# Optimization experiments

Measured on AMD Instinct MI355X. Metric: run time of the kernel, lower is better.

Reference implementation:

```python
"""Hybrid decoder trunk: DEPTH layers, each a single pre-RMSNorm mixer sub-layer with
parallel head groups (Hymba-style).

One combined input projection produces [u_ssm | gate_ssm | q | k | v | gate_ret].
Head group A is an S5-style complex-diagonal state-space layer (16-channel groups,
each driving a 64-dim complex state, ZOH discretisation, associative scan, Re(C s)+D u,
then GELU + sigmoid-GLU). Head group B is RetNet retention in chunkwise-recurrent form
(rotary positions, multi-scale per-head decay, per-head RMS group norm). Each branch
is rescaled by a learned vector and multiplied by its own SiLU gate, the branch outputs
are concatenated over head groups and mapped back by one output projection, then added
to the residual stream. A final RMSNorm follows the last layer.

Inputs:  x (BATCH, SEQ, D_MODEL) float32 plus per-layer stacked parameters.
Output:  (BATCH, SEQ, D_MODEL).
"""
import math
import jax, jax.numpy as jnp
from jax import lax

D_MODEL = 4096
BATCH = 4
SEQ = 2048
DEPTH = 2

D_SSM = D_MODEL // 2
D_RET = D_MODEL // 2
D_MIX = D_SSM + D_RET
SSM_GROUP = 16
N_SSM_GROUPS = D_SSM // SSM_GROUP
SSM_STATE = 64
RET_HEADS = 8
RET_HEAD_DIM = D_RET // RET_HEADS
RET_CHUNK = 128
ROPE_BASE = 10000.0
EPS = 1e-6
DT_MIN = 0.001
DT_MAX = 0.1
D_IN_PROJ = 2 * D_SSM + 4 * D_RET


def rmsnorm(x, w):
    xf = x.astype(jnp.float32)
    y = xf * lax.rsqrt(jnp.mean(xf * xf, axis=-1, keepdims=True) + EPS)
    return (y * w.astype(jnp.float32)).astype(x.dtype)


def s5_mixer(u, lam_re, lam_im, b_re, b_im, c_re, c_im, d_skip, log_dt, w_glu, b_glu):
    """u: (B, L, D_SSM) -> (B, L, D_SSM), causal complex-diagonal SSM + GLU."""
    f32 = jnp.float32
    bsz, seq, _ = u.shape
    ug = u.astype(f32).reshape(bsz, seq, N_SSM_GROUPS, SSM_GROUP)
    lr = lam_re.astype(f32)
    li = lam_im.astype(f32)
    dt = jnp.exp(log_dt.astype(f32))[:, None]
    mag = jnp.exp(lr * dt)
    ab_re = mag * jnp.cos(li * dt)
    ab_im = mag * jnp.sin(li * dt)
    num_re = ab_re - 1.0
    num_im = ab_im
    den = lr * lr + li * li
    co_re = (num_re * lr + num_im * li) / den
    co_im = (num_im * lr - num_re * li) / den
    br = b_re.astype(f32)
    bi = b_im.astype(f32)
    bb_re = co_re[..., None] * br - co_im[..., None] * bi
    bb_im = co_re[..., None] * bi + co_im[..., None] * br
    bu_re = jnp.einsum('blgh,gnh->blgn', ug, bb_re)
    bu_im = jnp.einsum('blgh,gnh->blgn', ug, bb_im)
    a_re = jnp.broadcast_to(ab_re, (1, seq) + ab_re.shape)
    a_im = jnp.broadcast_to(ab_im, (1, seq) + ab_im.shape)

    def combine(e1, e2):
        a1r, a1i, b1r, b1i = e1
        a2r, a2i, b2r, b2i = e2
        return (a2r * a1r - a2i * a1i,
                a2r * a1i + a2i * a1r,
                a2r * b1r - a2i * b1i + b2r,
                a2r * b1i + a2i * b1r + b2i)

    _, _, s_re, s_im = lax.associative_scan(combine, (a_re, a_im, bu_re, bu_im), axis=1)
    y = (jnp.einsum('blgn,ghn->blgh', s_re, c_re.astype(f32))
         - jnp.einsum('blgn,ghn->blgh', s_im, c_im.astype(f32))
         + d_skip.astype(f32).reshape(N_SSM_GROUPS, SSM_GROUP) * ug)
    y = jax.nn.gelu(y.reshape(bsz, seq, D_SSM))
    y = y * jax.nn.sigmoid(y @ w_glu.astype(f32) + b_glu.astype(f32))
    return y


def rope(t, cos, sin):
    half = t.shape[-1] // 2
    t1, t2 = t[..., :half], t[..., half:]
    return jnp.concatenate([t1 * cos - t2 * sin, t2 * cos + t1 * sin], axis=-1)


def retention_mixer(q, k, v):
    """q,k,v: (B, L, D_RET) -> (B, L, D_RET), chunkwise-recurrent retention."""
    f32 = jnp.float32
    bsz, seq, _ = q.shape
    nc = seq // RET_CHUNK

    def heads(t):
        return t.astype(f32).reshape(bsz, seq, RET_HEADS, RET_HEAD_DIM).transpose(0, 2, 1, 3)

    q, k, v = heads(q), heads(k), heads(v)
    pos = jnp.arange(seq, dtype=f32)
    inv_freq = ROPE_BASE ** (-jnp.arange(0, RET_HEAD_DIM, 2, dtype=f32) / RET_HEAD_DIM)
    ang = pos[:, None] * inv_freq[None, :]
    cos, sin = jnp.cos(ang), jnp.sin(ang)
    q = rope(q, cos, sin)
    k = rope(k, cos, sin) * (RET_HEAD_DIM ** -0.5)
    log_gamma = jnp.log1p(-jnp.power(2.0, -5.0 - jnp.arange(RET_HEADS, dtype=f32)))

    qc = q.reshape(bsz, RET_HEADS, nc, RET_CHUNK, RET_HEAD_DIM)
    kc = k.reshape(bsz, RET_HEADS, nc, RET_CHUNK, RET_HEAD_DIM)
    vc = v.reshape(bsz, RET_HEADS, nc, RET_CHUNK, RET_HEAD_DIM)
    idx = jnp.arange(RET_CHUNK, dtype=f32)
    rel = idx[:, None] - idx[None, :]
    causal = rel >= 0
    decay_in = jnp.where(causal[None],
                         jnp.exp(jnp.where(causal, rel, 0.0)[None] * log_gamma[:, None, None]),
                         0.0)
    scores = jnp.einsum('bhnid,bhnjd->bhnij', qc, kc) * decay_in[None, :, None]
    out_intra = jnp.einsum('bhnij,bhnje->bhnie', scores, vc)
    zeta = jnp.exp((RET_CHUNK - 1.0 - idx)[None, :] * log_gamma[:, None])
    u_chunk = jnp.einsum('bhnjd,bhnje,hj->bhnde', kc, vc, zeta)
    gamma_c = jnp.exp(RET_CHUNK * log_gamma)

    def step(r, u_i):
        return r * gamma_c[None, :, None, None] + u_i, r

    r0 = jnp.zeros((bsz, RET_HEADS, RET_HEAD_DIM, RET_HEAD_DIM), f32)
    _, r_prev = lax.scan(step, r0, jnp.moveaxis(u_chunk, 2, 0))
    xi = jnp.exp((idx + 1.0)[None, :] * log_gamma[:, None])
    out_cross = jnp.einsum('bhnid,nbhde->bhnie', qc, r_prev) * xi[None, :, None, :, None]
    out = (out_intra + out_cross).reshape(bsz, RET_HEADS, seq, RET_HEAD_DIM)
    out = out * lax.rsqrt(jnp.mean(out * out, axis=-1, keepdims=True) + EPS)
    return out.transpose(0, 2, 1, 3).reshape(bsz, seq, D_RET)


def hybrid_layer(x, norm_w, w_in, lam_re, lam_im, b_re, b_im, c_re, c_im, d_skip,
                 log_dt, w_glu, b_glu, ssm_norm_w, ret_norm_w, w_out):
    f32 = jnp.float32
    h = rmsnorm(x, norm_w)
    proj = h @ w_in
    o1 = D_SSM
    o2 = o1 + D_SSM
    o3 = o2 + D_RET
    o4 = o3 + D_RET
    o5 = o4 + D_RET
    u, g_ssm, q, k, v, g_ret = (proj[..., :o1], proj[..., o1:o2], proj[..., o2:o3],
                                proj[..., o3:o4], proj[..., o4:o5], proj[..., o5:])
    y_ssm = s5_mixer(u, lam_re, lam_im, b_re, b_im, c_re, c_im, d_skip, log_dt, w_glu, b_glu)
    y_ssm = rmsnorm(y_ssm, ssm_norm_w) * jax.nn.silu(g_ssm.astype(f32))
    y_ret = retention_mixer(q, k, v) * ret_norm_w.astype(f32) * jax.nn.silu(g_ret.astype(f32))
    y = jnp.concatenate([y_ssm, y_ret], axis=-1).astype(x.dtype)
    return x + y @ w_out


def setup_inputs(seed: int = 0) -> dict:
    key = jax.random.key(seed)
    ks = jax.random.split(key, 20)
    f32 = jnp.float32
    G, N, H = N_SSM_GROUPS, SSM_STATE, SSM_GROUP
    x = jax.random.normal(ks[0], (BATCH, SEQ, D_MODEL), f32)
    norm_w = 1.0 + 0.02 * jax.random.normal(ks[1], (DEPTH, D_MODEL), f32)
    w_in = jax.random.normal(ks[2], (DEPTH, D_MODEL, D_IN_PROJ), f32) * (D_MODEL ** -0.5)
    ssm_lambda_re = -0.5 + 0.01 * jax.random.normal(ks[3], (DEPTH, G, N), f32)
    ssm_lambda_im = (jnp.pi * jnp.arange(N, dtype=f32))[None, None, :] \
        + 0.01 * jax.random.normal(ks[4], (DEPTH, G, N), f32)
    ssm_b_re = jax.random.normal(ks[5], (DEPTH, G, N, H), f32) * ((2.0 * H) ** -0.5)
    ssm_b_im = jax.random.normal(ks[6], (DEPTH, G, N, H), f32) * ((2.0 * H) ** -0.5)
    ssm_c_re = jax.random.normal(ks[7], (DEPTH, G, H, N), f32) * (0.5 ** 0.5)
    ssm_c_im = jax.random.normal(ks[8], (DEPTH, G, H, N), f32) * (0.5 ** 0.5)
    ssm_d = jax.random.normal(ks[9], (DEPTH, D_SSM), f32)
    ssm_log_dt = jax.random.uniform(ks[10], (DEPTH, G), f32,
                                    minval=math.log(DT_MIN), maxval=math.log(DT_MAX))
    ssm_w_glu = jax.random.normal(ks[11], (DEPTH, D_SSM, D_SSM), f32) * (D_SSM ** -0.5)
    ssm_b_glu = 0.01 * jax.random.normal(ks[12], (DEPTH, D_SSM), f32)
    ssm_norm_w = 1.0 + 0.02 * jax.random.normal(ks[13], (DEPTH, D_SSM), f32)
    ret_norm_w = 1.0 + 0.02 * jax.random.normal(ks[14], (DEPTH, D_RET), f32)
    w_out = jax.random.normal(ks[15], (DEPTH, D_MIX, D_MODEL), f32) * (D_MIX ** -0.5)
    final_norm_w = 1.0 + 0.02 * jax.random.normal(ks[16], (D_MODEL,), f32)
    return {"x": x, "norm_w": norm_w, "w_in": w_in,
            "ssm_lambda_re": ssm_lambda_re, "ssm_lambda_im": ssm_lambda_im,
            "ssm_b_re": ssm_b_re, "ssm_b_im": ssm_b_im,
            "ssm_c_re": ssm_c_re, "ssm_c_im": ssm_c_im,
            "ssm_d": ssm_d, "ssm_log_dt": ssm_log_dt,
            "ssm_w_glu": ssm_w_glu, "ssm_b_glu": ssm_b_glu,
            "ssm_norm_w": ssm_norm_w, "ret_norm_w": ret_norm_w,
            "w_out": w_out, "final_norm_w": final_norm_w}


def reference(x, norm_w, w_in, ssm_lambda_re, ssm_lambda_im, ssm_b_re, ssm_b_im,
              ssm_c_re, ssm_c_im, ssm_d, ssm_log_dt, ssm_w_glu, ssm_b_glu,
              ssm_norm_w, ret_norm_w, w_out, final_norm_w):
    h = x
    for layer in range(DEPTH):
        h = hybrid_layer(h, norm_w[layer], w_in[layer],
                         ssm_lambda_re[layer], ssm_lambda_im[layer],
                         ssm_b_re[layer], ssm_b_im[layer],
                         ssm_c_re[layer], ssm_c_im[layer],
                         ssm_d[layer], ssm_log_dt[layer],
                         ssm_w_glu[layer], ssm_b_glu[layer],
                         ssm_norm_w[layer], ret_norm_w[layer], w_out[layer])
    return rmsnorm(h, final_norm_w)
```

## Files before the change

kernel.hip:

```cpp
#include <hip/hip_runtime.h>
#include <hip/hip_cooperative_groups.h>
#include <cstdio>
#include <cstdint>
namespace cg = cooperative_groups;

#ifndef FAST_SSM
#define FAST_SSM 1
#endif
#ifndef FAST_RET
#define FAST_RET 1
#endif

#ifndef ONE_LAUNCH
#define ONE_LAUNCH 1
#endif

#define LAS __attribute__((address_space(3)))
typedef unsigned short bf16_t;
typedef short bf16x8 __attribute__((ext_vector_type(8)));
typedef float f32x4 __attribute__((ext_vector_type(4)));
typedef float f32x2 __attribute__((ext_vector_type(2)));
typedef unsigned u32x4 __attribute__((ext_vector_type(4)));
typedef unsigned u32x2 __attribute__((ext_vector_type(2)));

constexpr int BATCH = 4, SEQ = 2048, DM = 4096, DEPTH = 2, DS = 2048, DR = 2048, NG = 128, SG = 16, NST = 64, RH = 8, RD = 256;
constexpr int NPROJ = 12288, MTOK = BATCH * SEQ;
constexpr float EPS = 1e-6f;
constexpr int TCH = 16;
constexpr int A2LD = 384;

constexpr size_t MiB = 1u << 20;
constexpr size_t WS_CTL = 0;
constexpr size_t WS_WTIN = 16 * MiB;
constexpr size_t WS_WTGLU = 208 * MiB;
constexpr size_t WS_WTOUT = 224 * MiB;
constexpr size_t WS_BT2 = 288 * MiB;
constexpr size_t WS_PM = 336 * MiB;
constexpr size_t WS_A16 = 368 * MiB;
constexpr size_t WS_ROPE = 369 * MiB;
constexpr size_t WS_SSQX = 371 * MiB;
constexpr size_t WS_SSQ2 = 373 * MiB;
constexpr size_t WS_XB = 384 * MiB;
constexpr size_t WS_X1 = 448 * MiB;
constexpr size_t WS_A2U = 576 * MiB;
constexpr size_t WS_GS = 624 * MiB, WS_Q = 656 * MiB, WS_K = 688 * MiB, WS_VT = 720 * MiB, WS_GR = 752 * MiB, WS_YG = 784 * MiB;
constexpr size_t WS_YCAT = 816 * MiB;
constexpr size_t WS_END = 880 * MiB;

constexpr int RING_BYTES = 131072;
constexpr int STASH_OFF = 155648;
constexpr int LDS_BYTES = 163840 - 4096;

__device__ __forceinline__ unsigned f2bf(float f) { unsigned u = __builtin_bit_cast(unsigned, f); return (u + 0x7fffu + ((u >> 16) & 1u)) >> 16; }
__device__ __forceinline__ unsigned pk2(float lo, float hi) { return f2bf(lo) | (f2bf(hi) << 16); }
__device__ __forceinline__ float bf2f(unsigned v) { return __builtin_bit_cast(float, v << 16); }
__device__ __forceinline__ unsigned cvt_pk_bf16(float lo, float hi) { unsigned r; asm volatile("v_cvt_pk_bf16_f32 %0, %1, %2" : "=v"(r) : "v"(lo), "v"(hi)); return r; }
__device__ __forceinline__ float silu_f(float x) { return x * __builtin_amdgcn_rcpf(1.f + __expf(-x)); }
__device__ __forceinline__ float sigmoid_f(float x) { return __builtin_amdgcn_rcpf(1.f + __expf(-x)); }
__device__ __forceinline__ float gelu_tanh_f(float x) {
    const float z = 0.7978845608028654f * (x + 0.044715f * x * x * x);
    const float th = 1.f - 2.f * __builtin_amdgcn_rcpf(1.f + __expf(2.f * z));
    return 0.5f * x * (1.f + th);
}
template <int X> __device__ __forceinline__ float xor_add(float v) {
    if constexpr (X == 32) { const unsigned u = __builtin_bit_cast(unsigned, v); auto r = __builtin_amdgcn_permlane32_swap(u, u, false, false);
        return __builtin_bit_cast(float, (unsigned)r[0]) + __builtin_bit_cast(float, (unsigned)r[1]); }
    else return v + __builtin_bit_cast(float, __builtin_amdgcn_ds_swizzle(__builtin_bit_cast(int, v), (X << 10) | 0x1f));
}
__device__ __forceinline__ float wave_sum(float v) {
    v = xor_add<1>(v); v = xor_add<2>(v); v = xor_add<4>(v); v = xor_add<8>(v); v = xor_add<16>(v); v = xor_add<32>(v);
    return v;
}
__device__ __forceinline__ void cis_d(double ph, float& c, float& s) {
    const double rv = ph * 0.15915494309189535;
    const float r = (float)(rv - __builtin_rint(rv));
    c = __builtin_amdgcn_cosf(r); s = __builtin_amdgcn_sinf(r);
}
#define LDS_WAIT() asm volatile("s_waitcnt lgkmcnt(0)" ::: "memory")
#define VM_WAIT() asm volatile("s_waitcnt vmcnt(0)" ::: "memory")

namespace pg8 {
constexpr int BM = 256, BK = 64, HALF = 128, HTB = HALF * BK * 2, STAGE_BYTES = 8 * HTB, NXCD = 8, WGM = 8;
__host__ __device__ __forceinline__ int lds_byte(int r, int c) { const int st = (r >> 4) * 2 + (c >> 5), rr = r & 15, cc = c & 31, ob = rr * 64 + cc * 2; return st * 1024 + (ob ^ (((ob >> 9) & 1) << 5)); }
__host__ __device__ __forceinline__ void stage_rc(int b, int& R, int& C) { const int st = b / 1024, sb = b % 1024, swz = sb ^ (((sb >> 9) & 1) << 5); R = (st >> 1) * 16 + swz / 64; C = (st & 1) * 32 + (swz % 64) / 2; }
__host__ __device__ __forceinline__ int perm32(int rho) { const int n = rho >> 4, i = rho & 15; return 8 * (i >> 2) + 4 * n + (i & 3); }

struct Unit { int pm, pn; };
struct Gemm { const bf16_t* A; const bf16_t* Bt; int K, lda, ldb, kmid; };

struct StaticOrder {
    int nM, nN, nwg, G, c;
    __host__ __device__ void init(int M, int N, int G_, int c_) { nM = M / BM; nN = N / BM; nwg = nM * nN; G = G_; c = c_; }
    __host__ __device__ bool next(int i, Unit& u) const {
        const long L = (long)i * G + c; if (L >= nwg) return false;
        int wgid = (int)L; { const int q = nwg / NXCD, r = nwg % NXCD, xcd = wgid % NXCD, off = wgid / NXCD; wgid = (xcd < r ? xcd * (q + 1) : r * (q + 1) + (xcd - r) * q) + off; }
        const int nig = WGM * nN, gid = wgid / nig, fm = gid * WGM, gsz = (nM - fm) < WGM ? (nM - fm) : WGM;
        u.pm = fm + ((wgid % nig) % gsz); u.pn = (wgid % nig) / gsz; return true;
    }
};
struct OneUnit {
    int pm, pn;
    __device__ __forceinline__ bool next(int i, Unit& u) const { if (i) return false; u.pm = pm; u.pn = pn; return true; }
};

template <class Epi, class Sched, bool ALIGN_EPI, bool SP2>
__device__ __forceinline__ void gemm_phase(LAS unsigned char* lds, const Gemm g, const Sched& S, const Epi& E, int tid_in) {
    int tid_ = tid_in; asm volatile("" : "+v"(tid_));
    const int tid = tid_, wid = __builtin_amdgcn_readfirstlane(tid >> 6), lane = tid & 63, wr = wid >> 2, wc = wid & 3, fr = lane & 15, fq = lane >> 4;
    const int K = g.K, nt = K / BK;
    unsigned voffA[2], voffB[2];
#pragma unroll
    for (int i = 0; i < 2; ++i) { int R, C; stage_rc(tid * 16 + i * 8192, R, C); const int Rb = Epi::PERM ? ((R & ~31) + perm32(R & 31)) : R;
        voffA[i] = (unsigned)(R * g.lda + C) * 2u; voffB[i] = (unsigned)(Rb * g.ldb + C) * 2u; }
    const size_t kstep = (size_t)(BK * 2);
    const size_t hstepA = (size_t)HALF * g.lda * 2, hstepB = (size_t)HALF * g.ldb * 2;
    const size_t tstepA = 2 * hstepA, tstepB = 2 * hstepB;
    const unsigned ldsw = (unsigned)wid * 1024u;
    const int aoff = lds_byte(wr * 64 + fr, fq * 8), boff = lds_byte(wc * 32 + fr, fq * 8);
#define PG8_SA(b, h) (((b) * 2 + (h)) * HTB)
#define PG8_SB(b, h) ((4 + (b) * 2 + (h)) * HTB)
#define PG8_STAGE(bufoff, gbase, voff) do { _Pragma("unroll") for (int _i = 0; _i < 2; ++_i) \
        __builtin_amdgcn_global_load_lds((const unsigned*)((const char*)(gbase) + (voff)[_i]), (LAS unsigned*)(lds + (bufoff) + ldsw + _i * 8192), 16, 0, 0); } while (0)
#define PG8_LDA(dst, b, h) do { _Pragma("unroll") for (int m = 0; m < 4; ++m) _Pragma("unroll") for (int k = 0; k < 2; ++k) dst[m][k] = *(const LAS bf16x8*)(lds + PG8_SA(b, h) + aoff + m * 2048 + k * 1024); } while (0)
#define PG8_LDB(dst, b, h) do { _Pragma("unroll") for (int n = 0; n < 2; ++n) _Pragma("unroll") for (int k = 0; k < 2; ++k) dst[n][k] = *(const LAS bf16x8*)(lds + PG8_SB(b, h) + boff + n * 2048 + k * 1024); } while (0)
#define PG8_MMA(ai, bj, At, Bt) do { __builtin_amdgcn_s_setprio(1); _Pragma("unroll") for (int m = 0; m < 4; ++m) _Pragma("unroll") for (int n = 0; n < 2; ++n) _Pragma("unroll") for (int k = 0; k < 2; ++k) \
        acc[ai][bj][m][n] = __builtin_amdgcn_mfma_f32_16x16x32_bf16(Bt[n][k], At[m][k], acc[ai][bj][m][n], 0, 0, 0); __builtin_amdgcn_s_setprio(0); } while (0)
#define PG8_WAIT_V(n) asm volatile("s_waitcnt vmcnt(" #n ")" ::: "memory")
#define PG8_WAIT_L(n) asm volatile("s_waitcnt lgkmcnt(" #n ")" ::: "memory")
#define PG8_BAR __builtin_amdgcn_s_barrier()
#define PG8_SCHED __builtin_amdgcn_sched_barrier(0)
    Unit cur, nxt; int ui = 0;
    if (!S.next(0, cur)) return;
    f32x4 acc[2][2][4][2];
#pragma unroll
    for (int a = 0; a < 2; ++a)
#pragma unroll
        for (int b = 0; b < 2; ++b)
#pragma unroll
            for (int m = 0; m < 4; ++m)
#pragma unroll
                for (int n = 0; n < 2; ++n) acc[a][b][m][n] = (f32x4){0.f, 0.f, 0.f, 0.f};
    bf16x8 At[4][2], B0[2][2], B1[2][2];
    const char* cA = (const char*)g.A + (size_t)cur.pm * tstepA; const char* cB = (const char*)g.Bt + (size_t)cur.pn * tstepB;
    if constexpr (SP2) {
        PG8_STAGE(PG8_SB(0, 0), cB, voffB); PG8_STAGE(PG8_SB(0, 1), cB + hstepB, voffB); PG8_STAGE(PG8_SA(0, 0), cA, voffA); PG8_STAGE(PG8_SA(0, 1), cA + hstepA, voffA);
        if (wr == 1) PG8_BAR;
        PG8_WAIT_V(2); PG8_BAR;
        PG8_STAGE(PG8_SB(1, 0), cB + kstep, voffB); PG8_STAGE(PG8_SA(1, 0), cA + kstep, voffA); PG8_STAGE(PG8_SB(1, 1), cB + hstepB + kstep, voffB);
        PG8_WAIT_V(6); PG8_BAR;
    } else {
        PG8_STAGE(PG8_SB(0, 0), cB, voffB); PG8_STAGE(PG8_SA(0, 0), cA, voffA); PG8_STAGE(PG8_SB(0, 1), cB + hstepB, voffB); PG8_STAGE(PG8_SA(0, 1), cA + hstepA, voffA);
        if (wr == 1) PG8_BAR;
        PG8_WAIT_V(4); PG8_BAR;
        PG8_STAGE(PG8_SB(1, 0), cB + kstep, voffB); PG8_STAGE(PG8_SA(1, 0), cA + kstep, voffA); PG8_STAGE(PG8_SB(1, 1), cB + hstepB + kstep, voffB);
        PG8_WAIT_V(6); PG8_BAR;
    }
    for (;;) {
        const bool has_next = S.next(ui + 1, nxt);
        const char* nA = has_next ? (const char*)g.A + (size_t)nxt.pm * tstepA : cA; const char* nB = has_next ? (const char*)g.Bt + (size_t)nxt.pn * tstepB : cB;
        for (int t = 0; t < nt; t += 2) {
            const bool last = (t == nt - 2);
            const char* a1 = cA + (size_t)(t + 1) * kstep;
            const char* a2 = last ? nA : cA + (size_t)(t + 2) * kstep; const char* b2 = last ? nB : cB + (size_t)(t + 2) * kstep;
            const char* a3 = a2 + kstep; const char* b3 = b2 + kstep;
            if constexpr (Epi::MIDK) { if (t == g.kmid) E.midk(acc, wr, fr); }
            if constexpr (SP2) {
            PG8_LDB(B0, 0, 0); PG8_LDB(B1, 0, 1); PG8_SCHED; PG8_LDA(At, 0, 0); PG8_STAGE(PG8_SA(1, 1), a1 + hstepA, voffA);
            PG8_WAIT_V(8); PG8_WAIT_L(0); PG8_BAR; PG8_MMA(0, 0, At, B0); PG8_MMA(0, 1, At, B1); PG8_BAR; PG8_SCHED;
            PG8_LDA(At, 0, 1); PG8_STAGE(PG8_SB(0, 0), b2, voffB); PG8_STAGE(PG8_SB(0, 1), b2 + hstepB, voffB); PG8_STAGE(PG8_SA(0, 0), a2, voffA);
            PG8_WAIT_V(8); PG8_WAIT_L(0); PG8_BAR; PG8_MMA(1, 0, At, B0); PG8_MMA(1, 1, At, B1); PG8_BAR; PG8_SCHED;
            PG8_LDB(B0, 1, 0); PG8_LDB(B1, 1, 1); PG8_SCHED; PG8_LDA(At, 1, 0); PG8_STAGE(PG8_SA(0, 1), a2 + hstepA, voffA);
            PG8_WAIT_V(8); PG8_WAIT_L(0); PG8_BAR; PG8_MMA(0, 0, At, B0); PG8_MMA(0, 1, At, B1); PG8_BAR; PG8_SCHED;
            PG8_LDA(At, 1, 1); PG8_STAGE(PG8_SB(1, 0), b3, voffB); PG8_STAGE(PG8_SB(1, 1), b3 + hstepB, voffB); PG8_STAGE(PG8_SA(1, 0), a3, voffA);
            PG8_WAIT_V(8); PG8_WAIT_L(0); PG8_BAR; PG8_MMA(1, 0, At, B0); PG8_MMA(1, 1, At, B1); PG8_BAR; PG8_SCHED;
            } else {
            PG8_LDB(B0, 0, 0); PG8_SCHED; PG8_LDA(At, 0, 0); PG8_STAGE(PG8_SA(1, 1), a1 + hstepA, voffA);
            PG8_WAIT_L(8); PG8_BAR; PG8_WAIT_L(0); PG8_MMA(0, 0, At, B0); PG8_BAR; PG8_SCHED;
            PG8_LDB(B1, 0, 1); PG8_STAGE(PG8_SB(0, 0), b2, voffB);
            PG8_BAR; PG8_WAIT_L(0); PG8_MMA(0, 1, At, B1); PG8_BAR;
            PG8_LDA(At, 0, 1); PG8_STAGE(PG8_SA(0, 0), a2, voffA);
            PG8_BAR; PG8_WAIT_L(0); PG8_MMA(1, 0, At, B0); PG8_BAR; PG8_SCHED;
            PG8_STAGE(PG8_SB(0, 1), b2 + hstepB, voffB);
            PG8_WAIT_V(6); PG8_BAR; PG8_MMA(1, 1, At, B1); PG8_BAR;
            PG8_LDB(B0, 1, 0); PG8_SCHED; PG8_LDA(At, 1, 0); PG8_STAGE(PG8_SA(0, 1), a2 + hstepA, voffA);
            PG8_WAIT_L(8); PG8_BAR; PG8_WAIT_L(0); PG8_MMA(0, 0, At, B0); PG8_BAR; PG8_SCHED;
            PG8_LDB(B1, 1, 1); PG8_STAGE(PG8_SB(1, 0), b3, voffB);
            PG8_BAR; PG8_WAIT_L(0); PG8_MMA(0, 1, At, B1); PG8_BAR;
            PG8_LDA(At, 1, 1); PG8_STAGE(PG8_SA(1, 0), a3, voffA);
            PG8_BAR; PG8_WAIT_L(0); PG8_MMA(1, 0, At, B0); PG8_BAR; PG8_SCHED;
            PG8_STAGE(PG8_SB(1, 1), b3 + hstepB, voffB);
            PG8_WAIT_V(6); PG8_BAR; PG8_MMA(1, 1, At, B1); PG8_BAR;
            }
        }
        if constexpr (ALIGN_EPI) { if (wr == 0) PG8_BAR; }
        if constexpr (!Epi::AFTER_DRAIN) { E(acc, cur, wr, wc, fr, fq); }
        if (!has_next) break;
#pragma unroll
        for (int a = 0; a < 2; ++a)
#pragma unroll
            for (int b = 0; b < 2; ++b)
#pragma unroll
                for (int m = 0; m < 4; ++m)
#pragma unroll
// ... 395 lines not shown
}


typedef float f32x16 __attribute__((ext_vector_type(16)));
constexpr int RT_K0 = 0, RT_V0 = 65536, RT_P = 131072, RT_RED = 147456, RT_OLD = 528;
#define RT_BAR() do { asm volatile("s_waitcnt lgkmcnt(0)" ::: "memory"); __builtin_amdgcn_s_barrier(); asm volatile("" ::: "memory"); } while (0)
__device__ __forceinline__ void p2_ret(const Frame& F) {
    int t_ = fresh_tid(F); asm volatile("" : "+v"(t_));
    const int tid = t_, lane = tid & 63, w = F.wave, wr = w & 3, wc = w >> 2, l31 = lane & 31, hh = lane >> 5;
    LAS unsigned char* lds = F.lds;
    const bf16_t* qg = (const bf16_t*)(F.ws + WS_Q); const bf16_t* kg = (const bf16_t*)(F.ws + WS_K); const bf16_t* vtg = (const bf16_t*)(F.ws + WS_VT);
    const bf16_t* grg = (const bf16_t*)(F.ws + WS_GR); bf16_t* ycat = (bf16_t*)(F.ws + WS_YCAT);
    const unsigned koff = (unsigned)((2 * w + hh) * 4096 + ((l31 ^ ((2 * w + hh) & 15)) << 4));
    const unsigned voff = (unsigned)((8 * w + (lane >> 3)) * 16384 + (((lane & 7) ^ (((lane >> 4) + 4 * w) & 7)) << 4));
    for (int it = F.vcu; it < BATCH * RH * 8; it += F.G) {
        const int bh = it >> 3, p = it & 7, b = bh >> 3, h = bh & 7;
        const float e = __builtin_amdgcn_exp2f((float)(-5 - h));
        const float lg2 = -(e * (1.f + e * (0.5f + e * (0.33333334f + e * (0.25f + e * (0.2f + e * 0.16666667f)))))) * 1.4426950408889634f;
        for (int uu = 0; uu < 2; ++uu) {
            const int qi = uu ? p : 15 - p, ntile = 2 * (qi + 1);
            const size_t tokq = (size_t)b * SEQ + qi * 128;
            bf16x8 qf[16];
            { const bf16_t* qp = qg + (tokq + wr * 32 + l31) * DR + h * 256 + 8 * hh;
#pragma unroll
              for (int s = 0; s < 16; ++s) qf[s] = *(const bf16x8*)(qp + 16 * s); }
            f32x16 oacc[4];
#pragma unroll
            for (int db = 0; db < 4; ++db)
#pragma unroll
                for (int r = 0; r < 16; ++r) oacc[db][r] = 0.f;
#define RT_DMA(kt_, bf_) do { const char* kb_ = (const char*)(kg + ((size_t)(b * SEQ + (kt_) * 64) * DR + h * 256)) + koff; const char* vb_ = (const char*)(vtg + ((size_t)(h * 256) * MTOK + b * SEQ + (kt_) * 64)) + voff; \
            _Pragma("unroll") for (int i_ = 0; i_ < 4; ++i_) __builtin_amdgcn_global_load_lds((const unsigned*)(kb_ + i_ * 65536), (LAS unsigned*)(lds + RT_K0 + (bf_) * 32768 + (w + 8 * i_) * 1024), 16, 0, 0); \
            _Pragma("unroll") for (int i_ = 0; i_ < 4; ++i_) __builtin_amdgcn_global_load_lds((const unsigned*)(vb_ + i_ * 1048576), (LAS unsigned*)(lds + RT_V0 + (bf_) * 32768 + (w + 8 * i_) * 1024), 16, 0, 0); } while (0)
            RT_DMA(0, 0);
            asm volatile("s_waitcnt vmcnt(0)" ::: "memory"); RT_BAR();
            for (int kt = 0; kt < ntile; ++kt) {
                const int bf = kt & 1;
                if (kt + 1 < ntile) RT_DMA(kt + 1, bf ^ 1);
                int lo_ = lane; asm volatile("" : "+v"(lo_));
                const int l31 = lo_ & 31, hh = lo_ >> 5, x15 = l31 & 15, m4 = ((l31 >> 1) & 7) << 4, lane = lo_;
                f32x16 st;
#pragma unroll
                for (int r = 0; r < 16; ++r) st[r] = 0.f;
                { const LAS unsigned char* kb = lds + RT_K0 + bf * 32768 + (32 * wc + l31) * 512;
#define RT_KRD(dst, s0) do { _Pragma("unroll") for (int j_ = 0; j_ < 4; ++j_) dst[j_] = *(const LAS bf16x8*)(kb + ((((2 * ((s0) + j_)) | hh) ^ x15) << 4)); } while (0)
#define RT_KMM(src, s0) do { _Pragma("unroll") for (int j_ = 0; j_ < 4; ++j_) st = __builtin_amdgcn_mfma_f32_32x32x16_bf16(src[j_], qf[(s0) + j_], st, 0, 0, 0); } while (0)
                  bf16x8 ka[4], kc[4];
                  RT_KRD(ka, 0); __builtin_amdgcn_sched_barrier(0);
                  RT_KRD(kc, 4); RT_KMM(ka, 0); __builtin_amdgcn_sched_barrier(0);
                  RT_KRD(ka, 8); RT_KMM(kc, 4); __builtin_amdgcn_sched_barrier(0);
                  RT_KRD(kc, 12); RT_KMM(ka, 8); __builtin_amdgcn_sched_barrier(0);
                  RT_KMM(kc, 12); __builtin_amdgcn_sched_barrier(0);
#undef RT_KRD
#undef RT_KMM
                }
                { const bool diag = kt >= 2 * qi;
                  unsigned pk[8];
                  if (!diag) { const float tf = __builtin_amdgcn_exp2f((float)(128 * (qi - (kt >> 1))) * lg2);
#pragma unroll
                      for (int i = 0; i < 8; ++i) pk[i] = cvt_pk_bf16(st[2 * i] * tf, st[2 * i + 1] * tf);
                  } else { const int lim = wr * 32 + l31 + (2 * qi - kt) * 64 - 32 * wc - 4 * hh;
#pragma unroll
                      for (int i = 0; i < 8; ++i) { const int r0 = 2 * i, r1 = 2 * i + 1, o0 = (r0 & 3) + 8 * (r0 >> 2), o1 = (r1 & 3) + 8 * (r1 >> 2);
                          pk[i] = cvt_pk_bf16((o0 <= lim) ? st[r0] : 0.f, (o1 <= lim) ? st[r1] : 0.f); } }
                  LAS unsigned char* pw = lds + RT_P + ((wr * 2 + wc) * 2) * 1024 + lane * 16;
                  *(LAS u32x4*)pw = (u32x4){pk[0], pk[1], pk[2], pk[3]}; *(LAS u32x4*)(pw + 1024) = (u32x4){pk[4], pk[5], pk[6], pk[7]}; }
                RT_BAR();
                { bf16x8 pf[2][2];
#pragma unroll
                  for (int kb2 = 0; kb2 < 2; ++kb2)
#pragma unroll
                      for (int s = 0; s < 2; ++s) pf[kb2][s] = *(const LAS bf16x8*)(lds + RT_P + ((wr * 2 + kb2) * 2 + s) * 1024 + lane * 16);
                  const LAS unsigned char* vb = lds + RT_V0 + bf * 32768 + (128 * wc + l31) * 128 + 8 * hh;
#define RT_VRD(dst, db) do { _Pragma("unroll") for (int j_ = 0; j_ < 4; ++j_) { const int v_ = 4 * (j_ >> 1) + 2 * (j_ & 1); \
                      const u32x2 lo_ = *(const LAS u32x2*)(vb + (db) * 4096 + ((v_ << 4) ^ m4)), hi_ = *(const LAS u32x2*)(vb + (db) * 4096 + (((v_ + 1) << 4) ^ m4)); \
                      dst[j_] = (u32x4){lo_.x, lo_.y, hi_.x, hi_.y}; } } while (0)
#define RT_VMM(src, db) do { _Pragma("unroll") for (int j_ = 0; j_ < 4; ++j_) oacc[db] = __builtin_amdgcn_mfma_f32_32x32x16_bf16(pf[j_ >> 1][j_ & 1], __builtin_bit_cast(bf16x8, src[j_]), oacc[db], 0, 0, 0); } while (0)
                  u32x4 va[4], vc[4];
                  RT_VRD(va, 0); __builtin_amdgcn_sched_barrier(0);
                  RT_VRD(vc, 1); RT_VMM(va, 0); __builtin_amdgcn_sched_barrier(0);
                  RT_VRD(va, 2); RT_VMM(vc, 1); __builtin_amdgcn_sched_barrier(0);
                  RT_VRD(vc, 3); RT_VMM(va, 2); __builtin_amdgcn_sched_barrier(0);
                  RT_VMM(vc, 3); __builtin_amdgcn_sched_barrier(0);
#undef RT_VRD
#undef RT_VMM
                }
                asm volatile("s_waitcnt vmcnt(0)" ::: "memory"); RT_BAR();
            }
            int le_ = tid; asm volatile("" : "+v"(le_));
            const int tide = le_, l31e = le_ & 31, hhe = (le_ >> 5) & 1;
            float ssr[16];
#pragma unroll
            for (int r = 0; r < 16; ++r) { float s2 = 0.f;
#pragma unroll
                for (int db = 0; db < 4; ++db) { const float o = oacc[db][r]; s2 += o * o; }
                s2 = xor_add<1>(s2); s2 = xor_add<2>(s2); s2 = xor_add<4>(s2); s2 = xor_add<8>(s2); s2 = xor_add<16>(s2); ssr[r] = s2; }
            if (l31e == 0) {
#pragma unroll
                for (int i = 0; i < 4; ++i) *(LAS f32x4*)(lds + RT_RED + w * 128 + hhe * 64 + i * 16) = (f32x4){ssr[4 * i], ssr[4 * i + 1], ssr[4 * i + 2], ssr[4 * i + 3]}; }
            RT_BAR();
#pragma unroll
            for (int i = 0; i < 4; ++i) { const f32x4 t = *(const LAS f32x4*)(lds + RT_RED + (w ^ 4) * 128 + hhe * 64 + i * 16);
#pragma unroll
                for (int j = 0; j < 4; ++j) ssr[4 * i + j] = __builtin_amdgcn_rsqf((ssr[4 * i + j] + t[j]) * (1.f / 256.f) + EPS); }
#pragma unroll
            for (int r = 0; r < 16; ++r) { LAS unsigned char* ow = lds + (wr * 32 + 4 * hhe + (r & 3) + 8 * (r >> 2)) * RT_OLD + (128 * wc + l31e) * 2;
#pragma unroll
                for (int db = 0; db < 4; ++db) *(LAS unsigned short*)(ow + db * 64) = (unsigned short)f2bf(oacc[db][r] * ssr[r]); }
            RT_BAR();
#pragma unroll
            for (int i = 0; i < 8; ++i) { const int idx = i * 512 + tide, row = idx >> 5, ch = idx & 31; const size_t tok = tokq + row;
                const u32x4 o = *(const LAS u32x4*)(lds + row * RT_OLD + ch * 16), gv = *(const u32x4*)(grg + tok * DR + h * 256 + ch * 8);
                u32x4 y;
                y.x = cvt_pk_bf16(bf2f(o.x & 0xffffu) * bf2f(gv.x & 0xffffu), bf2f(o.x >> 16) * bf2f(gv.x >> 16)); y.y = cvt_pk_bf16(bf2f(o.y & 0xffffu) * bf2f(gv.y & 0xffffu), bf2f(o.y >> 16) * bf2f(gv.y >> 16));
                y.z = cvt_pk_bf16(bf2f(o.z & 0xffffu) * bf2f(gv.z & 0xffffu), bf2f(o.z >> 16) * bf2f(gv.z >> 16)); y.w = cvt_pk_bf16(bf2f(o.w & 0xffffu) * bf2f(gv.w & 0xffffu), bf2f(o.w >> 16) * bf2f(gv.w >> 16));
                *(u32x4*)(ycat + tok * DM + DS + h * 256 + ch * 8) = y; }
            asm volatile("s_waitcnt vmcnt(0)" ::: "memory"); RT_BAR();
#undef RT_DMA
        }
    }
}

__device__ __forceinline__ void p3_glu(const Frame& F, ArgsP a, int l) {
    pg8::StaticOrder S; S.init(MTOK, DS, F.G, F.bid);
    pg8::Gemm g{(const bf16_t*)(F.ws + WS_YG), (const bf16_t*)(F.ws + WS_WTGLU) + (size_t)l * DS * DS, DS, DS, DS, -1};
    EpiGlu E{(const bf16_t*)(F.ws + WS_YG), (const bf16_t*)(F.ws + WS_GS), a->in[I_BGLU] + (size_t)l * DS, (bf16_t*)(F.ws + WS_YCAT), (float*)(F.ws + WS_SSQ2)};
    pg8::gemm_phase<EpiGlu, pg8::StaticOrder, true, true>(F.lds, g, S, E, fresh_tid(F));
}

__device__ __forceinline__ void p4_out(const Frame& F, ArgsP a, int l) {
    pg8::StaticOrder S; S.init(MTOK, DM, F.G, F.bid); Unit u0; S.next(0, u0);
    stash_rstd(F, (const float*)(F.ws + WS_SSQ2), 32, u0.pm, 1.f / DS);
    pg8::Gemm g{(const bf16_t*)(F.ws + WS_YCAT), (const bf16_t*)(F.ws + WS_WTOUT) + (size_t)l * DM * DM, DM, DM, DM, DS / 64};
    if (l == 0) { EpiOut<false> E{(const LAS float*)(F.lds + STASH_OFF), a->in[I_X], (bf16_t*)(F.ws + WS_XB), (float*)(F.ws + WS_SSQX)};
        pg8::gemm_phase<EpiOut<false>, pg8::StaticOrder, true, true>(F.lds, g, S, E, fresh_tid(F)); }
    else { EpiOut<true> E{(const LAS float*)(F.lds + STASH_OFF), (const void*)(F.ws + WS_XB), (bf16_t*)(F.ws + WS_XB), (float*)(F.ws + WS_SSQX)};
        pg8::gemm_phase<EpiOut<true>, pg8::StaticOrder, true, true>(F.lds, g, S, E, fresh_tid(F)); }
}

__device__ __forceinline__ void p5_final(const Frame& F, ArgsP a) {
    const int lane0 = fresh_tid(F) & 63;
    const int gw = F.vcu * 8 + F.wave, NGW = F.G * 8; const f32x4* fw = (const f32x4*)a->in[I_FNW];
    for (int m = gw; m < MTOK; m += NGW) {
        const float s = wave_sum(((const float*)(F.ws + WS_SSQX))[(size_t)m * 64 + lane0]); const float rstd = __builtin_amdgcn_rsqf(s * (1.f / DM) + EPS);
        const u32x4* xr = (const u32x4*)((const bf16_t*)(F.ws + WS_XB) + (size_t)m * DM) + lane0; f32x4* orow = (f32x4*)(a->out + (size_t)m * DM);
#pragma unroll
        for (int j = 0; j < 8; ++j) { const u32x4 v = xr[64 * j]; const int c4 = (64 * j + lane0) * 2;
            const f32x4 w0 = fw[c4], w1 = fw[c4 + 1];
            orow[c4] = (f32x4){bf2f(v.x & 0xffffu), bf2f(v.x >> 16), bf2f(v.y & 0xffffu), bf2f(v.y >> 16)} * rstd * w0;
            orow[c4 + 1] = (f32x4){bf2f(v.z & 0xffffu), bf2f(v.z >> 16), bf2f(v.w & 0xffffu), bf2f(v.w >> 16)} * rstd * w1; }
    }
}

constexpr int NPH = 2 + 4 * DEPTH;
__global__ void __launch_bounds__(512, 2) mk_fwd(Args args) {
    extern __shared__ __attribute__((aligned(16))) unsigned char lds_raw[];
    cg::grid_group grid = cg::this_grid();
    Frame F; F.lds = (LAS unsigned char*)lds_raw; F.G = gridDim.x;
    const int wave0 = __builtin_amdgcn_readfirstlane((int)threadIdx.x >> 6);
    for (int ph = args.ph_lo; ph < args.ph_hi; ++ph) {
        ArgsP ap = (ArgsP)__builtin_amdgcn_kernarg_segment_ptr(); asm volatile("" : "+s"(ap));
        { F.wave = wave0;
          int b_ = blockIdx.x; asm volatile("" : "+s"(b_)); F.bid = b_; F.vcu = (F.G % 8 == 0) ? (b_ % 8) * (F.G / 8) + b_ / 8 : b_;
          size_t z_ = 0; asm volatile("" : "+s"(z_)); F.ws = ap->ws + z_; }
#ifndef PHMASK
#define PHMASK 127
#endif
        if (ph == 0) { if (PHMASK & 1) p0_prologue(F, ap); }
        else if (ph == NPH - 1) { if (PHMASK & 32) p5_final(F, ap); }
        else { const int l = (ph - 1) >> 2, s = (ph - 1) & 3;
            if (s == 0) { if (PHMASK & 2) p1_inproj(F, l); }
            else if (s == 1) {
#if FAST_SSM
                if (PHMASK & 4) p2_ssm(F, ap, l);
#endif
#if FAST_RET
                if (PHMASK & 64) p2_ret(F);
#endif
            }
            else if (s == 2) { if (PHMASK & 8) p3_glu(F, ap, l); }
            else { if (PHMASK & 16) p4_out(F, ap, l); } }
#ifdef REPEAT_MASK
        __syncthreads();
        { const int s2 = (ph - 1) & 3, l2 = (ph - 1) >> 2;
          if (ph == 0) { if (REPEAT_MASK & 1) p0_prologue(F, ap); if (REPEAT_MASK >> 8) p0_prologue(F, ap, REPEAT_MASK >> 8); }
          else if (ph < NPH - 1) {
            if (s2 == 0 && (REPEAT_MASK & 2)) p1_inproj(F, l2);
            if (s2 == 1 && (REPEAT_MASK & 4)) p2_ssm(F, ap, l2);
            if (s2 == 1 && (REPEAT_MASK & 64)) p2_ret(F);
            if (s2 == 2 && (REPEAT_MASK & 8)) p3_glu(F, ap, l2);
            if (s2 == 3 && (REPEAT_MASK & 16)) p4_out(F, ap, l2); } }
#endif
        if (ph + 1 < args.ph_hi) grid.sync();
    }
}

__global__ void __launch_bounds__(64) naive_ssm(Args args, int l) {
    const int b = blockIdx.x >> 7, g = blockIdx.x & 127, lg = l * NG + g, n = threadIdx.x;
    const double dt = (double)expf(args.in[I_LOGDT][lg]);
    const float lr = args.in[I_LRE][lg * 64 + n], li = args.in[I_LIM][lg * 64 + n];
    float ac, as; cis_d((double)li * dt, ac, as); const float mag = expf(lr * (float)dt); const float ar = mag * ac, ai = mag * as;
    const float nr = ar - 1.f, ni = ai, den = lr * lr + li * li, cor = (nr * lr + ni * li) / den, coi = (ni * lr - nr * li) / den;
    float bbr[16], bbi[16], cr[16], ci[16];
#pragma unroll
    for (int h = 0; h < 16; ++h) { const float br = args.in[I_BRE][(size_t)(lg * 64 + n) * 16 + h], bi = args.in[I_BIM][(size_t)(lg * 64 + n) * 16 + h];
        bbr[h] = cor * br - coi * bi; bbi[h] = cor * bi + coi * br; cr[h] = args.in[I_CRE][(size_t)(lg * 16 + h) * 64 + n]; ci[h] = args.in[I_CIM][(size_t)(lg * 16 + h) * 64 + n]; }
    const float dsk = args.in[I_D][(size_t)l * DS + g * 16 + (n & 15)];
    const bf16_t* a2g = (const bf16_t*)(args.ws + WS_A2U) + (size_t)g * 512 * A2LD; bf16_t* yg = (bf16_t*)(args.ws + WS_YG);
    float sr = 0.f, si = 0.f;
    for (int t = 0; t < SEQ; ++t) {
        const u32x4* up = (const u32x4*)(a2g + (size_t)(b * 128 + (t >> 4)) * A2LD + (t & 15) * 16); const u32x4 u0 = up[0], u1 = up[1];
        float uv[16];
        uv[0] = bf2f(u0.x & 0xffffu); uv[1] = bf2f(u0.x >> 16); uv[2] = bf2f(u0.y & 0xffffu); uv[3] = bf2f(u0.y >> 16); uv[4] = bf2f(u0.z & 0xffffu); uv[5] = bf2f(u0.z >> 16); uv[6] = bf2f(u0.w & 0xffffu); uv[7] = bf2f(u0.w >> 16);
        uv[8] = bf2f(u1.x & 0xffffu); uv[9] = bf2f(u1.x >> 16); uv[10] = bf2f(u1.y & 0xffffu); uv[11] = bf2f(u1.y >> 16); uv[12] = bf2f(u1.z & 0xffffu); uv[13] = bf2f(u1.z >> 16); uv[14] = bf2f(u1.w & 0xffffu); uv[15] = bf2f(u1.w >> 16);
        float bur = 0.f, bui = 0.f;
#pragma unroll
        for (int h = 0; h < 16; ++h) { bur += bbr[h] * uv[h]; bui += bbi[h] * uv[h]; }
        const float nsr = ar * sr - ai * si + bur, nsi = ar * si + ai * sr + bui; sr = nsr; si = nsi;
        float y = 0.f, um = 0.f;
#pragma unroll
        for (int h = 0; h < 16; ++h) { const float p = wave_sum(cr[h] * sr - ci[h] * si); if (n == h) { y = p; um = uv[h]; } }
        if (n < 16) yg[(size_t)(b * SEQ + t) * DS + g * 16 + n] = (bf16_t)f2bf(gelu_tanh_f(y + dsk * um));
    }
}

constexpr int NR_KLD = 264;
__global__ void __launch_bounds__(256) naive_ret(Args args, int l) {
    extern __shared__ __attribute__((aligned(16))) unsigned char sm[];
    bf16_t* Qs = (bf16_t*)sm;
    bf16_t* Ks = Qs + 32 * 256;
    float* Ss = (float*)(Ks + 64 * NR_KLD);
    float* red = Ss + 32 * 64;
    const int qt = blockIdx.x & 63, h = (blockIdx.x >> 6) & 7, b = blockIdx.x >> 9, tid = threadIdx.x, lane = tid & 63, wv = tid >> 6;
    const bf16_t* q = (const bf16_t*)(args.ws + WS_Q); const bf16_t* k = (const bf16_t*)(args.ws + WS_K); const bf16_t* vt = (const bf16_t*)(args.ws + WS_VT); const bf16_t* gr = (const bf16_t*)(args.ws + WS_GR);
    const int tok0 = b * SEQ + qt * 32;
    for (int e = tid; e < 32 * 32; e += 256) { const int r = e >> 5, c = (e & 31) * 8; *(u32x4*)(Qs + r * 256 + c) = *(const u32x4*)(q + (size_t)(tok0 + r) * DR + h * 256 + c); }
    const float lg2 = log2f(1.f - exp2f(-5.f - (float)h));
    float o[32];
#pragma unroll
    for (int r = 0; r < 32; ++r) o[r] = 0.f;
    const int ntile = qt / 2 + 1;
    for (int kt = 0; kt < ntile; ++kt) {
        __syncthreads();
        for (int e = tid; e < 64 * 32; e += 256) { const int r = e >> 5, c = (e & 31) * 8; *(u32x4*)(Ks + r * NR_KLD + c) = *(const u32x4*)(k + (size_t)(b * SEQ + kt * 64 + r) * DR + h * 256 + c); }
        __syncthreads();
        { const int key = lane, rg = wv; float acc[8];
#pragma unroll
          for (int r = 0; r < 8; ++r) acc[r] = 0.f;
          for (int d = 0; d < 256; d += 8) { const u32x4 kv = *(const u32x4*)(Ks + key * NR_KLD + d);
              const float k0 = bf2f(kv.x & 0xffffu), k1 = bf2f(kv.x >> 16), k2 = bf2f(kv.y & 0xffffu), k3 = bf2f(kv.y >> 16), k4 = bf2f(kv.z & 0xffffu), k5 = bf2f(kv.z >> 16), k6 = bf2f(kv.w & 0xffffu), k7 = bf2f(kv.w >> 16);
#pragma unroll
              for (int r = 0; r < 8; ++r) { const u32x4 qv = *(const u32x4*)(Qs + (rg * 8 + r) * 256 + d);
                  acc[r] += bf2f(qv.x & 0xffffu) * k0 + bf2f(qv.x >> 16) * k1 + bf2f(qv.y & 0xffffu) * k2 + bf2f(qv.y >> 16) * k3 + bf2f(qv.z & 0xffffu) * k4 + bf2f(qv.z >> 16) * k5 + bf2f(qv.w & 0xffffu) * k6 + bf2f(qv.w >> 16) * k7; } }
#pragma unroll
          for (int r = 0; r < 8; ++r) { const int i = qt * 32 + rg * 8 + r, j = kt * 64 + key; Ss[(rg * 8 + r) * 64 + key] = (i >= j) ? acc[r] * exp2f((float)(128 * ((i >> 7) - (j >> 7))) * lg2) : 0.f; } }
        __syncthreads();
        { const bf16_t* vr = vt + (size_t)(h * 256 + tid) * MTOK + b * SEQ + kt * 64;
          for (int kk = 0; kk < 64; kk += 8) { const u32x4 vv = *(const u32x4*)(vr + kk);
              const float v0 = bf2f(vv.x & 0xffffu), v1 = bf2f(vv.x >> 16), v2 = bf2f(vv.y & 0xffffu), v3 = bf2f(vv.y >> 16), v4 = bf2f(vv.z & 0xffffu), v5 = bf2f(vv.z >> 16), v6 = bf2f(vv.w & 0xffffu), v7 = bf2f(vv.w >> 16);
#pragma unroll
              for (int r = 0; r < 32; ++r) { const f32x4 s0 = *(const f32x4*)(Ss + r * 64 + kk), s1 = *(const f32x4*)(Ss + r * 64 + kk + 4);
                  o[r] += s0[0] * v0 + s0[1] * v1 + s0[2] * v2 + s0[3] * v3 + s1[0] * v4 + s1[1] * v5 + s1[2] * v6 + s1[3] * v7; } } }
    }
    __syncthreads();
#pragma unroll
    for (int r = 0; r < 32; ++r) { const float p = wave_sum(o[r] * o[r]); if (lane == 0) red[r * 4 + wv] = p; }
    __syncthreads();
    bf16_t* ycat = (bf16_t*)(args.ws + WS_YCAT);
#pragma unroll
    for (int r = 0; r < 32; ++r) { const float ss = (red[r * 4] + red[r * 4 + 1]) + (red[r * 4 + 2] + red[r * 4 + 3]); const float rstd = __builtin_amdgcn_rsqf(ss * (1.f / 256.f) + EPS);
        const size_t tok = (size_t)(tok0 + r); ycat[tok * DM + DS + h * 256 + tid] = (bf16_t)f2bf(o[r] * rstd * bf2f(gr[tok * DR + h * 256 + tid])); }
}

extern "C" void kernel_launch(void* const* d_in, const int* in_sizes, int n_in, void* d_out, int out_size, void* d_ws, size_t ws_size, hipStream_t stream) {
    static int grid = 0;
    if (grid == 0) {
        if (n_in != 17 || in_sizes[0] != MTOK * DM || out_size != MTOK * DM || ws_size < WS_END) { fprintf(stderr, "kernel_launch: unexpected problem (n_in %d, x %d, out %d, ws %zu)\n", n_in, n_in > 0 ? in_sizes[0] : -1, out_size, ws_size); grid = -1; return; }
        int dev = 0, cus = 0, per_cu = 0;
        hipGetDevice(&dev); hipDeviceGetAttribute(&cus, hipDeviceAttributeMultiprocessorCount, dev);
        if (hipFuncSetAttribute((const void*)mk_fwd, hipFuncAttributeMaxDynamicSharedMemorySize, LDS_BYTES) != hipSuccess) { fprintf(stderr, "kernel_launch: hipFuncSetAttribute failed\n"); grid = -1; return; }
        hipFuncSetAttribute((const void*)naive_ret, hipFuncAttributeMaxDynamicSharedMemorySize, 65536);
        hipOccupancyMaxActiveBlocksPerMultiprocessor(&per_cu, (const void*)mk_fwd, 512, LDS_BYTES);
        (void)hipGetLastError();
        if (per_cu < 1) fprintf(stderr, "kernel_launch: occupancy query says %d blocks per CU\n", per_cu);
        grid = cus;
        if (grid != 256) fprintf(stderr, "kernel_launch: %d CUs (phase balance assumes 256)\n", grid);
        for (int c = 0; c < grid; ++c) { pg8::StaticOrder S; Unit u0, u;
            S.init(MTOK, 10240, grid, c); S.next(0, u0); for (int i = 1; S.next(i, u); ++i) if (u.pm != u0.pm) { fprintf(stderr, "kernel_launch: in-proj unit order breaks the one-panel-per-workgroup assumption\n"); grid = -1; return; }
            S.init(DR, MTOK, grid, c); S.next(0, u0); for (int i = 1; S.next(i, u); ++i) if (u.pn != u0.pn) { fprintf(stderr, "kernel_launch: V^T unit order breaks the assumption\n"); grid = -1; return; }
            S.init(MTOK, DM, grid, c); S.next(0, u0); for (int i = 1; S.next(i, u); ++i) if (u.pm != u0.pm) { fprintf(stderr, "kernel_launch: out-proj unit order breaks the assumption\n"); grid = -1; return; } }
    }
    if (grid < 0) return;
    Args a{};
    for (int i = 0; i < 17; ++i) a.in[i] = (const float*)d_in[i];
    a.out = (float*)d_out; a.ws = (unsigned char*)d_ws;
    auto launch = [&](int lo, int hi) { a.ph_lo = lo; a.ph_hi = hi; void* kargs[] = {&a};
        hipError_t e = hipLaunchCooperativeKernel((const void*)mk_fwd, dim3(grid), dim3(512), kargs, LDS_BYTES, stream);
        if (e != hipSuccess) fprintf(stderr, "kernel_launch: cooperative launch [%d,%d) failed: %s\n", lo, hi, hipGetErrorString(e)); };
#if FAST_SSM && FAST_RET && ONE_LAUNCH
    launch(0, NPH);
#else
    launch(0, 1);
    for (int l = 0; l < DEPTH; ++l) {
        launch(1 + 4 * l, 2 + 4 * l);
        launch(2 + 4 * l, 3 + 4 * l);
#if !FAST_SSM
        hipLaunchKernelGGL(naive_ssm, dim3(BATCH * NG), dim3(64), 0, stream, a, l);
#endif
#if !FAST_RET
        hipLaunchKernelGGL(naive_ret, dim3(BATCH * RH * 64), dim3(256), 32 * 256 * 2 + 64 * NR_KLD * 2 + 32 * 64 * 4 + 32 * 4 * 4, stream, a, l);
#endif
        launch(3 + 4 * l, 4 + 4 * l);
        launch(4 + 4 * l, 5 + 4 * l);
    }
    launch(NPH - 1, NPH);
#endif
}
```

Measured before the change: 2.700 ms.

## Replace cooperative grid sync with hierarchical per-XCD atomic barrier

Drops cooperative-groups grid.sync and cooperative launch in favour of a custom two-level barrier. Workgroups first arrive on a per-XCD counter, and the last arriver on each XCD then arrives on a top-level counter. Spins are bounded with sleeps and a timeout escape. The aim is to cut the cost of the nine grid-wide barriers per forward, and the barrier words are cleared with a memset before each launch. The risks are that co-residency is no longer guaranteed by a cooperative launch, and that a timeout break could silently desynchronise the phases.

```diff
diff --git a/kernel.hip b/kernel.hip
--- a/kernel.hip
+++ b/kernel.hip
@@ -1,8 +1,6 @@
 #include <hip/hip_runtime.h>
-#include <hip/hip_cooperative_groups.h>
 #include <cstdio>
 #include <cstdint>
-namespace cg = cooperative_groups;
 
 #ifndef FAST_SSM
 #define FAST_SSM 1
@@ -49,6 +47,7 @@
 
 constexpr int RING_BYTES = 131072;
 constexpr int STASH_OFF = 155648;
+constexpr int BAR_ST_OFF = 157696;
 constexpr int LDS_BYTES = 163840 - 4096;
 
 __device__ __forceinline__ unsigned f2bf(float f) { unsigned u = __builtin_bit_cast(unsigned, f); return (u + 0x7fffu + ((u >> 16) & 1u)) >> 16; }
@@ -750,11 +749,76 @@
     }
 }
 
+
+#define XB_TMO      128
+#define XB_XCNT(j)  (256  + 64 * (j))
+#define XB_XSUB(j)  (1280 + 64 * (j))
+#define XB_XGEN(j)  (2304 + 64 * (j))
+#define XB_TOP      3328
+#define XB_TOPGEN   3392
+#define XCD_BAR_WORDS 3456
+#define XB_SPIN_CAP (1u << 18)
+__device__ __forceinline__ unsigned xb_ld(unsigned* p)              { return __hip_atomic_load(p, __ATOMIC_RELAXED, __HIP_MEMORY_SCOPE_AGENT); }
+__device__ __forceinline__ unsigned xb_add(unsigned* p, unsigned v) { return __hip_atomic_fetch_add(p, v, __ATOMIC_RELAXED, __HIP_MEMORY_SCOPE_AGENT); }
+__device__ __forceinline__ unsigned xb_xcc_id() { return (unsigned)__builtin_amdgcn_s_getreg((3 << 11) | 20) & 0xFu; }
+#define XB_SPIN(cond, bar) do { unsigned _sp = 0; while (cond) { __builtin_amdgcn_s_sleep(1); \
+    if ((++_sp & 255u) == 0u) { if (xb_ld(&(bar)[XB_TMO])) break; if (_sp > XB_SPIN_CAP) { atomicAdd(&(bar)[XB_TMO], 1u); break; } } } } while (0)
+struct XcdBarrier { unsigned* bar; unsigned x; volatile LAS unsigned* st; };
+__device__ __forceinline__ XcdBarrier xcd_barrier_post(unsigned* bar, volatile LAS unsigned* st, bool leader) {
+    XcdBarrier b; b.bar = bar; b.x = xb_xcc_id(); b.st = st;
+    if (leader) (void)xb_add(&bar[XB_XCNT(b.x)], 1u);
+    return b;
+}
+__device__ __forceinline__ void xcd_barrier_complete(unsigned* bar, unsigned x, unsigned& nloc, unsigned& nx) {
+    const unsigned G = gridDim.x * gridDim.y * gridDim.z;
+    unsigned sum, cnt, mine, sp = 0u;
+    for (;;) {
+        sum = 0u; cnt = 0u; mine = 0u;
+#pragma unroll
+        for (unsigned j = 0; j < 16; ++j) { const unsigned c = xb_ld(&bar[XB_XCNT(j)]); sum += c; cnt += (c > 0u) ? 1u : 0u; mine = (j == x) ? c : mine; }
+        if (sum == G) break;
+        __builtin_amdgcn_s_sleep(1);
+        if ((++sp & 255u) == 0u) { if (xb_ld(&bar[XB_TMO])) break; if (sp > XB_SPIN_CAP) { atomicAdd(&bar[XB_TMO], 1u); break; } }
+    }
+    nloc = mine > 0u ? mine : 1u; nx = cnt > 0u ? cnt : 1u;
+}
+__device__ __forceinline__ void xcd_barrier(const XcdBarrier& b, bool leader) {
+    asm volatile("s_waitcnt vmcnt(0)" ::: "memory");
+    __syncthreads();
+    if (leader) {
+        unsigned* bar = b.bar;
+        __builtin_amdgcn_s_waitcnt(0);
+        unsigned nloc = b.st[0], nx = b.st[1];
+        if (nloc == 0u) { xcd_barrier_complete(bar, b.x, nloc, nx); b.st[0] = nloc; b.st[1] = nx; }
+        const unsigned old = xb_add(&bar[XB_XSUB(b.x)], 1u);
+        const unsigned gen = old / nloc;
+        if (old + 1u == (gen + 1u) * nloc) {
+            __builtin_amdgcn_fence(__ATOMIC_RELEASE, "agent");
+            asm volatile("s_waitcnt vmcnt(0)" ::: "memory");
+            const unsigned og = xb_add(&bar[XB_TOP], 1u);
+            const unsigned tg = og / nx;
+            if (og + 1u == (tg + 1u) * nx) xb_add(&bar[XB_TOPGEN], 1u);
+            else XB_SPIN(xb_ld(&bar[XB_TOPGEN]) == tg, bar);
+            __builtin_amdgcn_fence(__ATOMIC_ACQUIRE, "agent");
+            xb_add(&bar[XB_XGEN(b.x)], 1u);
+            asm volatile("s_waitcnt vmcnt(0)" ::: "memory");
+        } else {
+            XB_SPIN(xb_ld(&bar[XB_XGEN(b.x)]) == gen, bar);
+            __builtin_amdgcn_fence(__ATOMIC_ACQUIRE, "agent");
+            asm volatile("s_waitcnt vmcnt(0)" ::: "memory");
+        }
+    }
+    __syncthreads();
+}
+
 constexpr int NPH = 2 + 4 * DEPTH;
 __global__ void __launch_bounds__(512, 2) mk_fwd(Args args) {
     extern __shared__ __attribute__((aligned(16))) unsigned char lds_raw[];
-    cg::grid_group grid = cg::this_grid();
     Frame F; F.lds = (LAS unsigned char*)lds_raw; F.G = gridDim.x;
+    volatile LAS unsigned* bst = (volatile LAS unsigned*)(F.lds + BAR_ST_OFF);
+    if (threadIdx.x < 2) bst[threadIdx.x] = 0u;
+    __syncthreads();
+    const XcdBarrier gbar = xcd_barrier_post((unsigned*)(args.ws + WS_CTL), bst, threadIdx.x == 0);
     const int wave0 = __builtin_amdgcn_readfirstlane((int)threadIdx.x >> 6);
     for (int ph = args.ph_lo; ph < args.ph_hi; ++ph) {
         ArgsP ap = (ArgsP)__builtin_amdgcn_kernarg_segment_ptr(); asm volatile("" : "+s"(ap));
@@ -789,7 +853,7 @@
             if (s2 == 2 && (REPEAT_MASK & 8)) p3_glu(F, ap, l2);
             if (s2 == 3 && (REPEAT_MASK & 16)) p4_out(F, ap, l2); } }
 #endif
-        if (ph + 1 < args.ph_hi) grid.sync();
+        if (ph + 1 < args.ph_hi) xcd_barrier(gbar, fresh_tid(F) == 0);
     }
 }
 
@@ -892,9 +956,11 @@
     Args a{};
     for (int i = 0; i < 17; ++i) a.in[i] = (const float*)d_in[i];
     a.out = (float*)d_out; a.ws = (unsigned char*)d_ws;
-    auto launch = [&](int lo, int hi) { a.ph_lo = lo; a.ph_hi = hi; void* kargs[] = {&a};
-        hipError_t e = hipLaunchCooperativeKernel((const void*)mk_fwd, dim3(grid), dim3(512), kargs, LDS_BYTES, stream);
-        if (e != hipSuccess) fprintf(stderr, "kernel_launch: cooperative launch [%d,%d) failed: %s\n", lo, hi, hipGetErrorString(e)); };
+    if (hipMemsetAsync((char*)d_ws + WS_CTL, 0, 16384, stream) != hipSuccess) { fprintf(stderr, "kernel_launch: hipMemsetAsync of the barrier words failed\n"); return; }
+    auto launch = [&](int lo, int hi) { a.ph_lo = lo; a.ph_hi = hi;
+        hipLaunchKernelGGL(mk_fwd, dim3(grid), dim3(512), LDS_BYTES, stream, a);
+        const hipError_t e = hipPeekAtLastError();
+        if (e != hipSuccess) fprintf(stderr, "kernel_launch: launch [%d,%d) failed: %s\n", lo, hi, hipGetErrorString(e)); };
 #if FAST_SSM && FAST_RET && ONE_LAUNCH
     launch(0, NPH);
 #else
```

Measured after the change: 2.515 ms. 1.07x faster.
